# Optimization experiments

Hardware: AMD Instinct MI355X
Metric: run time of the kernel (lower is better)

## Reference

```python
import jax, jax.numpy as jnp
from jax import lax
import numpy as np

D_MODEL = 2048
BATCH = 16
SEQ = 256
DEPTH = 4
DEC_BATCH = 8
DEC_SEQ = 1024

GRID_W = 64
N_AB = (DEPTH + 1) // 2
N_POOL = DEPTH // 2
C_A = D_MODEL // 2
HEAD_A = 64
H_A = C_A // HEAD_A
DECAY_LORA = 64
ICLR_LORA = 64
GATE_LORA = 160
C_B = D_MODEL // 2
HEAD_B = 128
H_B = C_B // HEAD_B
CONV_W = 3
CHUNK = 64
C_PA = 3 * C_A + 2 * DECAY_LORA + 2 * ICLR_LORA + GATE_LORA
C_PB = 4 * C_B + 4 * H_B
C_IN = C_PA + C_PB
POOL_WINDOWS = (2, 4, 8, 16)
N_POOL_GROUPS = 4
C_G = D_MODEL // N_POOL_GROUPS
D_FF = ((8 * D_MODEL + 3 * 256 - 1) // (3 * 256)) * 256
RMS_EPS = 1e-6
GN_EPS = 64e-5


def _rmsnorm(x, w):
    xf = x.astype(jnp.float32)
    y = xf * lax.rsqrt(jnp.mean(xf * xf, -1, keepdims=True) + RMS_EPS)
    return (y * w.astype(jnp.float32)).astype(x.dtype)


def _l2norm(x, eps):
    return x * lax.rsqrt(jnp.sum(x * x, -1, keepdims=True) + eps)


def _from_prev(x, axis):
    pad = [(0, 0)] * x.ndim
    pad[axis] = (1, 0)
    return lax.slice_in_dim(jnp.pad(x, pad), 0, x.shape[axis], axis=axis)


def _from_next(x, axis):
    pad = [(0, 0)] * x.ndim
    pad[axis] = (0, 1)
    return lax.slice_in_dim(jnp.pad(x, pad), 1, x.shape[axis] + 1, axis=axis)


def _token_shift(p, grid):
    b, t, ch = p.shape
    if grid:
        rows = t // GRID_W
        p4 = p.reshape(b, rows, GRID_W, ch // 4, 4)
        s = jnp.stack([_from_prev(p4[..., 0], 2), _from_next(p4[..., 1], 2),
                       _from_prev(p4[..., 2], 1), _from_next(p4[..., 3], 1)], -1)
    else:
        p2 = p.reshape(b, t, ch // 2, 2)
        s = jnp.stack([_from_prev(p2[..., 0], 1), _from_next(p2[..., 1], 1)], -1)
    return s.reshape(b, t, ch)


def _centred_dwconv(x, w):
    t = x.shape[1]
    half = CONV_W // 2
    xp = jnp.pad(x, ((0, 0), (half, CONV_W - 1 - half), (0, 0)))
    return sum(xp[:, j:j + t] * w[j] for j in range(CONV_W))


def _groupnorm_heads(y, w, b):
    mu = jnp.mean(y, -1, keepdims=True)
    var = jnp.mean(jnp.square(y - mu), -1, keepdims=True)
    return (y - mu) * lax.rsqrt(var + GN_EPS) * w + b


def _rwkv7_scan(r, w, k, v, a, bb, s0, reverse):
    def step(S, inp):
        r_t, w_t, k_t, v_t, a_t, b_t = inp
        sa = jnp.einsum('bhvk,bhk->bhv', S, a_t)
        S = S * w_t[:, :, None, :] + sa[..., None] * b_t[:, :, None, :] + v_t[..., None] * k_t[:, :, None, :]
        return S, jnp.einsum('bhvk,bhk->bhv', S, r_t)
    xs = tuple(jnp.moveaxis(z, 1, 0) for z in (r, w, k, v, a, bb))
    S, ys = lax.scan(step, s0, xs, reverse=reverse)
    return jnp.moveaxis(ys, 0, 1), S


def _gdn_chunked(q, k, v, g, beta, s0):
    bn, t, h, dk = q.shape
    dv = v.shape[-1]
    n = t // CHUNK

    def blk(z):
        return jnp.moveaxis(z.reshape(bn, n, CHUNK, *z.shape[2:]), 3, 2)
    q = blk(q) * (dk ** -0.5)
    k = blk(k)
    v = blk(v)
    beta = blk(beta)
    g = jnp.cumsum(blk(g), axis=-1)
    idx = jnp.arange(CHUNK)
    incl = idx[:, None] >= idx[None, :]
    strict = idx[:, None] > idx[None, :]
    decay = jnp.exp(jnp.where(incl, g[..., :, None] - g[..., None, :], -jnp.inf))
    kb = k * beta[..., None]
    lmat = jnp.einsum('bnhik,bnhjk->bnhij', kb, k) * decay * strict
    amat = lmat + jnp.eye(CHUNK, dtype=lmat.dtype)
    rhs = jnp.concatenate([v * beta[..., None], kb * jnp.exp(g)[..., None]], -1)
    sol = lax.linalg.triangular_solve(amat, rhs, left_side=True, lower=True, unit_diagonal=True)
    u, wy = sol[..., :dv], sol[..., dv:]
    attn = jnp.einsum('bnhik,bnhjk->bnhij', q, k) * decay
    qg = q * jnp.exp(g)[..., None]
    g_last = g[..., -1]
    k_dec = k * jnp.exp(g_last[..., None] - g)[..., None]

    def step(S, inp):
        qg_c, w_c, u_c, attn_c, kd_c, gl_c = inp
        v_new = u_c - jnp.einsum('bhck,bhkv->bhcv', w_c, S)
        o = jnp.einsum('bhck,bhkv->bhcv', qg_c, S) + jnp.einsum('bhij,bhjv->bhiv', attn_c, v_new)
        S = S * jnp.exp(gl_c)[..., None, None] + jnp.einsum('bhck,bhcv->bhkv', kd_c, v_new)
        return S, o
    xs = tuple(jnp.moveaxis(z, 1, 0) for z in (qg, wy, u, attn, k_dec, g_last))
    S, o = lax.scan(step, s0, xs)
    o = jnp.transpose(o, (1, 0, 3, 2, 4)).reshape(bn, t, h, dv)
    return o, S


def _mixer_ab(h, grid, s_rwkv0, s_delta0, w_in, w_out, mu, w0, w2, a0, a2, g2, k_k, k_a, r_k,
              ln_w, ln_b, conv_w, a_log, dt_bias, gn_w):
    f32 = jnp.float32
    b, t, _ = h.shape
    p = h @ w_in
    pa = p[..., :C_PA]
    pa = (pa + (_token_shift(pa, grid) - pa) * mu).astype(f32)
    r, k, v, w_lo, a_lo, g_lo = jnp.split(
        pa, [C_A, 2 * C_A, 3 * C_A, 3 * C_A + 2 * DECAY_LORA, 3 * C_A + 2 * DECAY_LORA + 2 * ICLR_LORA], -1)
    w_lo = jnp.tanh(w_lo.reshape(b, t, 2, DECAY_LORA))
    a_lo = a_lo.reshape(b, t, 2, ICLR_LORA)
    w_log = -jax.nn.softplus(-(w0 + jnp.einsum('btdr,drc->btdc', w_lo, w2))) - 0.5
    decay = jnp.exp(-jnp.exp(w_log))
    iclr = jax.nn.sigmoid(a0 + jnp.einsum('btdr,drc->btdc', a_lo, a2))
    gate = jax.nn.sigmoid(g_lo) @ g2

    def heads(z):
        return z.reshape(b, t, H_A, HEAD_A)
    kk = _l2norm(heads(k * k_k), 1e-12)
    rh, vh = heads(r), heads(v)
    lnw, lnb = ln_w.reshape(H_A, HEAD_A), ln_b.reshape(H_A, HEAD_A)
    ys, fin_a = [], []
    for d in range(2):
        k_d = heads(k * (1 + (iclr[:, :, d] - 1) * k_a))
        y_d, s_d = _rwkv7_scan(rh, heads(decay[:, :, d]), k_d, vh, -kk, kk * heads(iclr[:, :, d]),
                               s_rwkv0[:, d].astype(f32), d == 1)
        ys.append(_groupnorm_heads(y_d, lnw, lnb) + jnp.sum(rh * k_d * r_k, -1, keepdims=True) * vh)
        fin_a.append(s_d)
    o_a = (ys[0] + ys[1]).reshape(b, t, C_A) * gate
    pb = p[..., C_PA:]
    qkv = jax.nn.silu(_centred_dwconv(pb[..., :3 * C_B], conv_w)).astype(f32)
    qd, kd, vd = jnp.split(qkv, 3, -1)
    qd = _l2norm(qd.reshape(b, t, H_B, HEAD_B), 1e-6)
    kd = _l2norm(kd.reshape(b, t, H_B, HEAD_B), 1e-6)
    vd = vd.reshape(b, t, H_B, HEAD_B)
    z = pb[..., 3 * C_B:4 * C_B].astype(f32).reshape(b, t, H_B, HEAD_B)
    beta = jax.nn.sigmoid(pb[..., 4 * C_B:4 * C_B + 2 * H_B].astype(f32)).reshape(b, t, 2, H_B)
    alpha = pb[..., 4 * C_B + 2 * H_B:].astype(f32).reshape(b, t, 2, H_B)
    g_log = -jnp.exp(a_log) * jax.nn.softplus(alpha + dt_bias)
    o_f, s_f = _gdn_chunked(qd, kd, vd, g_log[:, :, 0], beta[:, :, 0], s_delta0[:, 0].astype(f32))
    fl = lambda u_: jnp.flip(u_, 1)
    o_r, s_r = _gdn_chunked(fl(qd), fl(kd), fl(vd), fl(g_log[:, :, 1]), fl(beta[:, :, 1]),
                            s_delta0[:, 1].astype(f32))
    o_bd = o_f + fl(o_r)
    o_bd = o_bd * lax.rsqrt(jnp.mean(o_bd * o_bd, -1, keepdims=True) + RMS_EPS) * gn_w * jax.nn.silu(z)
    o_b = o_bd.reshape(b, t, C_B)
    out = jnp.concatenate([o_a, o_b], -1).astype(h.dtype) @ w_out
    return out, jnp.stack(fin_a, 1).astype(h.dtype), jnp.stack([s_f, s_r], 1).astype(h.dtype)


def _multiscale_pool(h, w_pool, scale):
    f32 = jnp.float32
    b, t, _ = h.shape
    hf = h.astype(f32)
    cs = jnp.pad(jnp.cumsum(hf, 1), ((0, 0), (1, 0), (0, 0)))
    pos = jnp.arange(t)
    means = []
    for gi, win in enumerate(POOL_WINDOWS):
        lo = jnp.clip(pos - win // 2, 0, t)
        hi = jnp.clip(pos - win // 2 + win, 0, t)
        cg = cs[..., gi * C_G:(gi + 1) * C_G]
        s = jnp.take(cg, hi, axis=1) - jnp.take(cg, lo, axis=1)
        means.append(s / (hi - lo).astype(f32)[:, None])
    p = jnp.stack(means, 2) - hf.reshape(b, t, N_POOL_GROUPS, C_G)
    y = jnp.einsum('btgc,gce->btge', p, w_pool).reshape(b, t, D_MODEL)
    return (y * scale).astype(h.dtype)


def _swiglu(h, wg, wu, wd):
    return (jax.nn.silu(h @ wg) * (h @ wu)) @ wd


def _trunk(x, cond, grid, s_rwkv0, s_delta0, shared, ab, pool, keep_state):
    mod_w, mod_b, norm_mix_w, norm_ffn_w, norm_final_w, w_gate, w_up, w_down = shared
    pool_w, pool_scale = pool
    cond_act = jax.nn.silu(cond)
    st_r, st_d = [], []
    for l in range(DEPTH):
        mod = (cond_act @ mod_w[l] + mod_b[l]).reshape(cond.shape[0], 1, 6, D_MODEL)
        shift_m, scale_m, gate_m, shift_f, scale_f, gate_f = (mod[:, :, j] for j in range(6))
        h = _rmsnorm(x, norm_mix_w[l]) * (1 + scale_m) + shift_m
        i = l // 2
        if l % 2 == 0:
            out, s_r, s_d = _mixer_ab(h, grid, s_rwkv0[:, i], s_delta0[:, i], *(prm[i] for prm in ab))
            if keep_state:
                st_r.append(s_r)
                st_d.append(s_d)
        else:
            out = _multiscale_pool(h, pool_w[i], pool_scale[i])
        x = x + gate_m * out
        h = _rmsnorm(x, norm_ffn_w[l]) * (1 + scale_f) + shift_f
        x = x + gate_f * _swiglu(h, w_gate[l], w_up[l], w_down[l])
    y = _rmsnorm(x, norm_final_w)
    if keep_state:
        return y, jnp.stack(st_r, 1), jnp.stack(st_d, 1)
    return y, None, None


def setup_inputs(seed: int = 0) -> dict:
    key = jax.random.key(seed)
    ks = iter(jax.random.split(key, 48))
    f32 = jnp.float32
    D = D_MODEL

    def nrm(shape, s):
        return jax.random.normal(next(ks), shape, f32) * s

    def uni(shape, lo, hi):
        return jax.random.uniform(next(ks), shape, f32, minval=lo, maxval=hi)

    dt = jnp.exp(uni((N_AB, 2, H_B), float(np.log(1e-3)), float(np.log(1e-1))))
    return {
        'x_prompt': nrm((BATCH, SEQ, D), 1.0),
        'x_sample': nrm((DEC_BATCH, DEC_SEQ, D), 1.0),
        'state_rwkv': nrm((DEC_BATCH, N_AB, 2, H_A, HEAD_A, HEAD_A), 1.0),
        'state_delta': nrm((DEC_BATCH, N_AB, 2, H_B, HEAD_B, HEAD_B), 0.3),
        'c': nrm((DEC_BATCH, D), 1.0),
        'c_ctx': nrm((D,), 1.0),
        'mod_w': nrm((DEPTH, D, 6 * D), 0.5 * D ** -0.5),
# ... rest of the reference not shown
```

## Files before the change

kernel.hip:

```cpp
#include <hip/hip_runtime.h>
#include <cstdio>
#include <cstdint>

namespace pg8 {
#define PG8_LAS __attribute__((address_space(3)))
typedef unsigned short bf16_t;
typedef short bf16x8 __attribute__((ext_vector_type(8)));
typedef float f32x4 __attribute__((ext_vector_type(4)));
typedef unsigned u32x4 __attribute__((ext_vector_type(4)));
constexpr int BM = 256, BK = 64, HALF = 128, HTB = HALF * BK * 2  , STAGE_BYTES = 8 * HTB, NXCD = 8, WGM = 8;

__host__ __device__ __forceinline__ int lds_byte(int r, int c) { const int st = (r >> 4) * 2 + (c >> 5), rr = r & 15, cc = c & 31, ob = rr * 64 + cc * 2; return st * 1024 + (ob ^ (((ob >> 9) & 1) << 5)); }
__host__ __device__ __forceinline__ void stage_rc(int b, int& R, int& C) { const int st = b / 1024, sb = b % 1024, swz = sb ^ (((sb >> 9) & 1) << 5); R = (st >> 1) * 16 + swz / 64; C = (st & 1) * 32 + (swz % 64) / 2; }
__host__ __device__ __forceinline__ int perm32(int rho) { const int n = rho >> 4, i = rho & 15; return 8 * (i >> 2) + 4 * n + (i & 3); }

struct Unit { int pm, pn; };
struct Gemm { const bf16_t* A; const bf16_t* Bt; int M, N, K, lda, ldb, gsh, gk; };

struct StaticOrder {
    int nM, nN, nwg, G, c;
    __host__ __device__ void init(int M, int N, int G_, int c_) { nM = M / BM; nN = N / BM; nwg = nM * nN; G = G_; c = c_; }
    __host__ __device__ bool next(int i, Unit& u) const {
        const long L = (long)i * G + c; if (L >= nwg) return false;
        int wgid = (int)L; { const int q = nwg / NXCD, r = nwg % NXCD, xcd = wgid % NXCD, off = wgid / NXCD; wgid = (xcd < r ? xcd * (q + 1) : r * (q + 1) + (xcd - r) * q) + off; }
// ... 415 lines not shown
__device__ __forceinline__ void ph_pool(const Args& a) {
    const int tid = opaque_tid(), lane = tid & 63, wave = __builtin_amdgcn_readfirstlane(tid >> 6);
    const int gw = blockIdx.x * NWAVES + wave, NGW = gridDim.x * NWAVES;
    const bf16* H = (const bf16*)(a.ws + WS_H); bf16* O = (bf16*)(a.ws + WS_O);
    for (int m = gw; m < NTOK; m += NGW) {
        const bool samp = m >= NPROMPT; const int T = samp ? 1024 : 256; const int base = samp ? NPROMPT + (((m - NPROMPT) >> 10) << 10) : (m >> 8) << 8; const int t = m - base;
#pragma unroll
        for (int g = 0; g < 4; ++g) {
            const int win = 2 << g; int lo = t - win / 2, hi = lo + win; lo = lo < 0 ? 0 : lo; hi = hi > T ? T : hi;
            const int c = g * 512 + lane * 8;
            float s[8];
#pragma unroll
            for (int e = 0; e < 8; ++e) s[e] = 0.f;
            for (int r = lo; r < hi; ++r) { const v4u w = *(const v4u*)(H + (size_t)(base + r) * D + c);
                s[0] += bflo(w.x); s[1] += bfhi(w.x); s[2] += bflo(w.y); s[3] += bfhi(w.y); s[4] += bflo(w.z); s[5] += bfhi(w.z); s[6] += bflo(w.w); s[7] += bfhi(w.w); }
            const float inv = 1.0f / (float)(hi - lo);
            const v4u w = *(const v4u*)(H + (size_t)m * D + c);
            v4u o; o.x = pk2(s[0] * inv - bflo(w.x), s[1] * inv - bfhi(w.x)); o.y = pk2(s[2] * inv - bflo(w.y), s[3] * inv - bfhi(w.y));
            o.z = pk2(s[4] * inv - bflo(w.z), s[5] * inv - bfhi(w.z)); o.w = pk2(s[6] * inv - bflo(w.w), s[7] * inv - bfhi(w.w));
            *(v4u*)(O + (size_t)m * D + c) = o;
        }
    }
}

typedef short sfrag __attribute__((ext_vector_type(8)));
union Frag { sfrag v; unsigned u[4]; };
typedef __bf16 bf16x2_t __attribute__((ext_vector_type(2)));
__device__ __forceinline__ unsigned cvtpk(float lo, float hi) { const f32x2 v = {lo, hi}; return __builtin_bit_cast(unsigned, __builtin_convertvector(v, bf16x2_t)); }
__device__ __forceinline__ f32x4 mma(const Frag& A, const Frag& B, f32x4 C) { return __builtin_amdgcn_mfma_f32_16x16x32_bf16(A.v, B.v, C, 0, 0, 0); }
__device__ __forceinline__ Frag feed1(f32x4 d0) { Frag f; f.u[0] = cvtpk(d0.x, d0.y); f.u[1] = cvtpk(d0.z, d0.w); f.u[2] = 0u; f.u[3] = 0u; return f; }
__device__ __forceinline__ Frag feed2(f32x4 d0, f32x4 d1) { Frag f; f.u[0] = cvtpk(d0.x, d0.y); f.u[1] = cvtpk(d0.z, d0.w); f.u[2] = cvtpk(d1.x, d1.y); f.u[3] = cvtpk(d1.z, d1.w); return f; }
#define DPP_SHR(x, n, fill) __builtin_bit_cast(float, __builtin_amdgcn_update_dpp(__builtin_bit_cast(int, (float)(fill)), __builtin_bit_cast(int, (float)(x)), 0x110 + (n), 0xf, 0xf, false))
__device__ __forceinline__ float row_scan16(float x) { x += DPP_SHR(x, 1, 0.f); x += DPP_SHR(x, 2, 0.f); x += DPP_SHR(x, 4, 0.f); x += DPP_SHR(x, 8, 0.f); return x; }
__device__ __forceinline__ float lane_get(float x, int src) { return __builtin_bit_cast(float, __builtin_amdgcn_ds_bpermute(src << 2, __builtin_bit_cast(int, x))); }
constexpr f32x4 F4Z = {0.f, 0.f, 0.f, 0.f};
__device__ __forceinline__ f32x4 tri_inv_T(f32x4 dL, f32x4 dLT, f32x4 eye) {
    const Frag fL = feed1(dL), fLT = feed1(dLT);
    const f32x4 L2 = mma(fLT, fL, F4Z), L2T = mma(fL, fLT, F4Z);
    const Frag f2 = feed1(L2), f2T = feed1(L2T);
    const f32x4 L4 = mma(f2T, f2, F4Z), L4T = mma(f2, f2T, F4Z);
    const f32x4 L8 = mma(feed1(L4T), feed1(L4), F4Z);
    const f32x4 R1 = mma(feed1(L2 + eye), feed1(dLT + eye), F4Z);
    const f32x4 R2 = mma(feed1(L4 + eye), feed1(R1), F4Z);
    return mma(feed1(L8 + eye), feed1(R2), F4Z);
}

__device__ __forceinline__ void rwkv_task(const Args& a, int i, int s, int h, int d, int lane, LAS float* wscr) {
    constexpr size_t S1 = (size_t)NTOK * 1024;
    const bf16* RW = (const bf16*)(a.ws + WS_SC);
    float* Y = (float*)(a.ws + WS_Y) + d * S1;
    const int T = s < 16 ? 256 : 1024; const int row0 = s < 16 ? s * 256 : NPROMPT + (s - 16) * 1024;
    const int c = lane & 15, q = lane >> 4;
    f32x4 S[4][4];
    if (s >= 16) { const float* s0 = a.in[I_SRW] + ((((size_t)(s - 16) * 2 + i) * 2 + d) * 16 + h) * 4096;
#pragma unroll
        for (int kt = 0; kt < 4; ++kt)
#pragma unroll
            for (int vt = 0; vt < 4; ++vt) S[kt][vt] = *(const f32x4*)(s0 + (16 * vt + c) * 64 + 16 * kt + 4 * q); }
    else {
#pragma unroll
        for (int kt = 0; kt < 4; ++kt)
#pragma unroll
            for (int vt = 0; vt < 4; ++vt) S[kt][vt] = F4Z; }
    Frag sel[2];
#pragma unroll
    for (int p = 0; p < 2; ++p)
#pragma unroll
        for (int j = 0; j < 4; ++j) { const int e0 = 2 * j - 4 * p; const bool on = ((lane >> 2) & 3) == q && (e0 == (lane & 3) || e0 + 1 == (lane & 3)) && (j >> 1) == p;
            sel[p].u[j] = on ? (((lane & 1) == 0) ? 0x00003F80u : 0x3F800000u) : 0u; }
    bool mlt[4], mle[4]; f32x4 eye;
#pragma unroll
    for (int n = 0; n < 4; ++n) { mlt[n] = (4 * q + n) < c; mle[n] = (4 * q + n) <= c; eye[n] = (4 * q + n) == c ? 1.f : 0.f; }
    const int nch = T >> 4;
    const int kof = (3 + d) * 64, bof = (5 + d) * 64, lof = (7 + d) * 64;
    v2u nr[4], na[4], nk[4], nb[4], nlw[4], nv[4];
    for (int ch = 0; ch < nch; ++ch) {
        { const int tok = d ? T - 1 - (16 * ch + c) : 16 * ch + c; const bf16* rw = RW + ((size_t)(row0 + tok) * 16 + h) * 576 + 4 * q;
#pragma unroll
            for (int g = 0; g < 4; ++g) { nr[g] = *(const v2u*)(rw + 16 * g); na[g] = *(const v2u*)(rw + 64 + 16 * g); nk[g] = *(const v2u*)(rw + kof + 16 * g); nb[g] = *(const v2u*)(rw + bof + 16 * g); nlw[g] = *(const v2u*)(rw + lof + 16 * g); nv[g] = *(const v2u*)(rw + 128 + 16 * g); } }
        Frag f_at[2], f_rt[2], f_bt[2], f_kt[2], f_bh[2], f_kh[2], f_v[2];
#pragma unroll
        for (int g = 0; g < 4; ++g) {
            const int ks = g >> 1, hf = g & 1;
// ... 7 lines not shown
                const float ec = lane_get(E1, (lane & 48) | 15); wscr[(g * 4 + n) * 64 + lane] = ec;
                at[n] = a_[n] * E3; rt[n] = r_[n] * E1; bt[n] = b_[n] * E2; kt[n] = k_[n] * E2; bh[n] = bt[n] * ec; kh[n] = kt[n] * ec;
            }
            f_at[ks].u[2 * hf] = cvtpk(at[0], at[1]); f_at[ks].u[2 * hf + 1] = cvtpk(at[2], at[3]); f_rt[ks].u[2 * hf] = cvtpk(rt[0], rt[1]); f_rt[ks].u[2 * hf + 1] = cvtpk(rt[2], rt[3]);
            f_bt[ks].u[2 * hf] = cvtpk(bt[0], bt[1]); f_bt[ks].u[2 * hf + 1] = cvtpk(bt[2], bt[3]); f_kt[ks].u[2 * hf] = cvtpk(kt[0], kt[1]); f_kt[ks].u[2 * hf + 1] = cvtpk(kt[2], kt[3]);
            f_bh[ks].u[2 * hf] = cvtpk(bh[0], bh[1]); f_bh[ks].u[2 * hf + 1] = cvtpk(bh[2], bh[3]); f_kh[ks].u[2 * hf] = cvtpk(kh[0], kh[1]); f_kh[ks].u[2 * hf + 1] = cvtpk(kh[2], kh[3]);
            f_v[ks].u[2 * hf] = nv[g].x; f_v[ks].u[2 * hf + 1] = nv[g].y;
            __builtin_amdgcn_sched_barrier(0);
        }
        v2u pV[4]; LAS v4u* sBK = (LAS v4u*)(wscr + 1024);
#pragma unroll
        for (int g = 0; g < 4; ++g) { const f32x4 dv = mma(f_v[g >> 1], sel[g & 1], F4Z); pV[g].x = cvtpk(dv.x, dv.y); pV[g].y = cvtpk(dv.z, dv.w);
            const Frag fb = feed2(mma(f_bh[g >> 1], sel[g & 1], F4Z), mma(f_kh[g >> 1], sel[g & 1], F4Z)); sBK[g * 64 + lane] = (v4u){fb.u[0], fb.u[1], fb.u[2], fb.u[3]}; }
        __builtin_amdgcn_sched_barrier(0);
        f32x4 dLab = mma(f_at[1], f_bt[1], mma(f_at[0], f_bt[0], F4Z));
        f32x4 dLabT = mma(f_bt[1], f_at[1], mma(f_bt[0], f_at[0], F4Z));
        f32x4 dLakT = mma(f_kt[1], f_at[1], mma(f_kt[0], f_at[0], F4Z));
        f32x4 dArbT = mma(f_bt[1], f_rt[1], mma(f_bt[0], f_rt[0], F4Z));
        f32x4 dArkT = mma(f_kt[1], f_rt[1], mma(f_kt[0], f_rt[0], F4Z));
#pragma unroll
        for (int n = 0; n < 4; ++n) { dLab[n] = (c < 4 * q + n) ? dLab[n] : 0.f; dLabT[n] = mlt[n] ? dLabT[n] : 0.f; dLakT[n] = mlt[n] ? dLakT[n] : 0.f; dArbT[n] = mle[n] ? dArbT[n] : 0.f; dArkT[n] = mle[n] ? dArkT[n] : 0.f; }
        const Frag fTT = feed1(tri_inv_T(dLab, dLabT, eye)), fLakT = feed1(dLakT), fArbT = feed1(dArbT), fArkT = feed1(dArkT);
        __builtin_amdgcn_sched_barrier(0);
        v2u pSA[4];
        const int tokbase = 16 * ch + 4 * q;
#pragma unroll
        for (int vt = 0; vt < 4; ++vt) {
            const Frag fS0 = feed2(S[0][vt], S[1][vt]), fS1 = feed2(S[2][vt], S[3][vt]); Frag fV; fV.u[0] = pV[vt].x; fV.u[1] = pV[vt].y; fV.u[2] = 0u; fV.u[3] = 0u;
            f32x4 rhs = mma(f_at[1], fS1, mma(f_at[0], fS0, F4Z)); rhs = mma(fLakT, fV, rhs);
            const f32x4 sa = mma(fTT, feed1(rhs), F4Z); pSA[vt].x = cvtpk(sa.x, sa.y); pSA[vt].y = cvtpk(sa.z, sa.w);
            Frag fSA; fSA.u[0] = pSA[vt].x; fSA.u[1] = pSA[vt].y; fSA.u[2] = 0u; fSA.u[3] = 0u;
            f32x4 y = mma(f_rt[1], fS1, mma(f_rt[0], fS0, F4Z)); y = mma(fArbT, fSA, y); y = mma(fArkT, fV, y);
#pragma unroll
            for (int n = 0; n < 4; ++n) { const int t = tokbase + n; const int tok = d ? T - 1 - t : t; Y[(size_t)(row0 + tok) * 1024 + h * 64 + 16 * vt + c] = y[n]; }
            __builtin_amdgcn_sched_barrier(0);
        }
#pragma unroll
        for (int vt = 0; vt < 4; ++vt) { Frag fB; fB.u[0] = pSA[vt].x; fB.u[1] = pSA[vt].y; fB.u[2] = pV[vt].x; fB.u[3] = pV[vt].y;
#pragma unroll
            for (int kt = 0; kt < 4; ++kt) { f32x4 cin;
#pragma unroll
                for (int n = 0; n < 4; ++n) cin[n] = S[kt][vt][n] * wscr[(kt * 4 + n) * 64 + lane];
                const v4u w = sBK[kt * 64 + lane]; Frag fbk; fbk.u[0] = w.x; fbk.u[1] = w.y; fbk.u[2] = w.z; fbk.u[3] = w.w;
                S[kt][vt] = mma(fbk, fB, cin); } }
    }
    if (s < 16) { float* so = a.out + OUT_SRW + ((((size_t)s * 2 + i) * 2 + d) * 16 + h) * 4096;
#pragma unroll
        for (int kt = 0; kt < 4; ++kt)
#pragma unroll
            for (int vt = 0; vt < 4; ++vt) *(f32x4*)(so + (16 * vt + c) * 64 + 16 * kt + 4 * q) = S[kt][vt]; }
}

__device__ __forceinline__ Frag scale_frag(const Frag& x, float sc) { Frag f;
#pragma unroll
    for (int j = 0; j < 4; ++j) f.u[j] = cvtpk(bflo(x.u[j]) * sc, bfhi(x.u[j]) * sc);
    return f; }
__device__ __forceinline__ void gdn_task(const Args& a, int i, int s, int h, int d, int vb, int lane, LAS float* wscr) {
    constexpr size_t S1 = (size_t)NTOK * 1024;
    const bf16* GD = (const bf16*)(a.ws + WS_SC) + 9 * S1;
    const float* BETA = (const float*)(a.ws + WS_SMALL) + (size_t)NTOK * 32; const float* GG = BETA + (size_t)NTOK * 16;
    float* O = (float*)(a.ws + WS_Y) + 2 * S1 + d * S1;
    const int T = s < 16 ? 256 : 1024; const int row0 = s < 16 ? s * 256 : NPROMPT + (s - 16) * 1024;
    const int c = lane & 15, q = lane >> 4;
    f32x4 S[8][2];
    if (s >= 16) { const float* s0 = a.in[I_SDL] + ((((size_t)(s - 16) * 2 + i) * 2 + d) * 8 + h) * 16384 + 32 * vb + c;
#pragma unroll
        for (int kt = 0; kt < 8; ++kt)
#pragma unroll
            for (int vt = 0; vt < 2; ++vt)
#pragma unroll
                for (int n = 0; n < 4; ++n) S[kt][vt][n] = s0[(16 * kt + 4 * q + n) * 128 + 16 * vt]; }
    else {
#pragma unroll
        for (int kt = 0; kt < 8; ++kt) { S[kt][0] = F4Z; S[kt][1] = F4Z; } }
    Frag sel[2];
#pragma unroll
    for (int p = 0; p < 2; ++p)
#pragma unroll
        for (int j = 0; j < 4; ++j) { const int e0 = 2 * j - 4 * p; const bool on = ((lane >> 2) & 3) == q && (e0 == (lane & 3) || e0 + 1 == (lane & 3)) && (j >> 1) == p;
            sel[p].u[j] = on ? (((lane & 1) == 0) ? 0x00003F80u : 0x3F800000u) : 0u; }
    f32x4 eye;
#pragma unroll
    for (int n = 0; n < 4; ++n) eye[n] = (4 * q + n) == c ? 1.f : 0.f;
    const int nch = T >> 4;
    Frag nk[4], nq[4], nv; float nbeta, ng;
    { const int tok = d ? T - 1 - c : c; const size_t row = row0 + tok; const bf16* gd = GD + (row * 8 + h) * 384 + 4 * q;
#pragma unroll
        for (int ks = 0; ks < 4; ++ks) { const v2u k0 = *(const v2u*)(gd + 128 + 32 * ks), k1 = *(const v2u*)(gd + 128 + 32 * ks + 16), q0 = *(const v2u*)(gd + 32 * ks), q1 = *(const v2u*)(gd + 32 * ks + 16);
            nk[ks].u[0] = k0.x; nk[ks].u[1] = k0.y; nk[ks].u[2] = k1.x; nk[ks].u[3] = k1.y; nq[ks].u[0] = q0.x; nq[ks].u[1] = q0.y; nq[ks].u[2] = q1.x; nq[ks].u[3] = q1.y; }
        { const v2u v0 = *(const v2u*)(gd + 256 + 32 * vb), v1 = *(const v2u*)(gd + 256 + 32 * vb + 16); nv.u[0] = v0.x; nv.u[1] = v0.y; nv.u[2] = v1.x; nv.u[3] = v1.y; }
        nbeta = BETA[row * 16 + d * 8 + h]; ng = GG[row * 16 + d * 8 + h]; }
    for (int ch = 0; ch < nch; ++ch) {
        const float beta = nbeta, gl = ng;
        const float G = row_scan16(gl); const float GC = lane_get(G, (lane & 48) | 15);
// ... 2 lines not shown
        for (int n = 0; n < 4; ++n) { Grow[n] = lane_get(G, (lane & 48) | (4 * q + n)); Brow[n] = lane_get(beta, (lane & 48) | (4 * q + n)); }
        const float eG = __builtin_amdgcn_exp2f(G), eGCG = __builtin_amdgcn_exp2f(GC - G), eGC = __builtin_amdgcn_exp2f(GC);
        f32x4 dKK = F4Z, dKQ = F4Z;
#pragma unroll
        for (int ks = 0; ks < 4; ++ks) { dKK = mma(nk[ks], nk[ks], dKK); dKQ = mma(nk[ks], nq[ks], dKQ); }
        f32x4 dL, dLT, dAtT;
#pragma unroll
        for (int n = 0; n < 4; ++n) { const int r = 4 * q + n;
            const float eij = __builtin_amdgcn_exp2f(fminf(Grow[n] - G, 0.f)), eji = __builtin_amdgcn_exp2f(fminf(G - Grow[n], 0.f));
            dL[n] = (c < r) ? -Brow[n] * dKK[n] * eij : 0.f;
            dLT[n] = (r < c) ? -beta * dKK[n] * eji : 0.f;
            dAtT[n] = (r <= c) ? dKQ[n] * eji * 0.08838834764831845f : 0.f; }
        const Frag fTT = feed1(tri_inv_T(dL, dLT, eye)), fAtT = feed1(dAtT);
        f32x4 dV[2]; dV[0] = mma(nv, sel[0], F4Z); dV[1] = mma(nv, sel[1], F4Z);
        LAS v2u* sKd = (LAS v2u*)wscr;
#pragma unroll
        for (int ks = 0; ks < 4; ++ks) { const Frag kd = scale_frag(nk[ks], eGCG); const f32x4 t0 = mma(kd, sel[0], F4Z), t1 = mma(kd, sel[1], F4Z);
            sKd[(2 * ks) * 64 + lane] = (v2u){cvtpk(t0.x, t0.y), cvtpk(t0.z, t0.w)}; sKd[(2 * ks + 1) * 64 + lane] = (v2u){cvtpk(t1.x, t1.y), cvtpk(t1.z, t1.w)}; }
        Frag fX[4], fQg[4];
#pragma unroll
        for (int ks = 0; ks < 4; ++ks) { fX[ks] = scale_frag(nk[ks], beta * eG); fQg[ks] = scale_frag(nq[ks], eG * 0.08838834764831845f); }
        const int tokbase = 16 * ch + 4 * q;
#pragma unroll
        for (int vt = 0; vt < 2; ++vt) {
            f32x4 M = F4Z, o = F4Z;
#pragma unroll
            for (int ks = 0; ks < 4; ++ks) { const Frag fS = feed2(S[2 * ks][vt], S[2 * ks + 1][vt]); M = mma(fX[ks], fS, M); o = mma(fQg[ks], fS, o); }
            f32x4 rhs;
#pragma unroll
            for (int n = 0; n < 4; ++n) rhs[n] = Brow[n] * dV[vt][n] - M[n];
            const Frag fVn = feed1(mma(fTT, feed1(rhs), F4Z));
            o = mma(fAtT, fVn, o);
#pragma unroll
            for (int n = 0; n < 4; ++n) { const int t = tokbase + n; const int tok = d ? T - 1 - t : t; O[(size_t)(row0 + tok) * 1024 + h * 128 + 32 * vb + 16 * vt + c] = o[n]; }
#pragma unroll
            for (int kt = 0; kt < 8; ++kt) { const v2u w = sKd[kt * 64 + lane]; Frag fK; fK.u[0] = w.x; fK.u[1] = w.y; fK.u[2] = 0u; fK.u[3] = 0u; S[kt][vt] = mma(fK, fVn, S[kt][vt] * eGC); }
        }
        asm volatile("" ::: "memory");
        { const int chn = ch + 1 < nch ? ch + 1 : ch; const int tok = d ? T - 1 - (16 * chn + c) : 16 * chn + c; const size_t row = row0 + tok; const bf16* gd = GD + (row * 8 + h) * 384 + 4 * q;
#pragma unroll
            for (int ks = 0; ks < 4; ++ks) { const v2u k0 = *(const v2u*)(gd + 128 + 32 * ks), k1 = *(const v2u*)(gd + 128 + 32 * ks + 16), q0 = *(const v2u*)(gd + 32 * ks), q1 = *(const v2u*)(gd + 32 * ks + 16);
                nk[ks].u[0] = k0.x; nk[ks].u[1] = k0.y; nk[ks].u[2] = k1.x; nk[ks].u[3] = k1.y; nq[ks].u[0] = q0.x; nq[ks].u[1] = q0.y; nq[ks].u[2] = q1.x; nq[ks].u[3] = q1.y; }
            { const v2u v0 = *(const v2u*)(gd + 256 + 32 * vb), v1 = *(const v2u*)(gd + 256 + 32 * vb + 16); nv.u[0] = v0.x; nv.u[1] = v0.y; nv.u[2] = v1.x; nv.u[3] = v1.y; }
            nbeta = BETA[row * 16 + d * 8 + h]; ng = GG[row * 16 + d * 8 + h]; }
    }
    if (s < 16) { float* so = a.out + OUT_SDL + ((((size_t)s * 2 + i) * 2 + d) * 8 + h) * 16384 + 32 * vb + c;
#pragma unroll
        for (int kt = 0; kt < 8; ++kt)
#pragma unroll
            for (int vt = 0; vt < 2; ++vt)
#pragma unroll
                for (int n = 0; n < 4; ++n) so[(16 * kt + 4 * q + n) * 128 + 16 * vt] = S[kt][vt][n]; }
}
__device__ __forceinline__ void ph_scan(const Args& a, LAS unsigned char* lds, int i) {
    const int tid = opaque_tid(), lane = tid & 63, wave = __builtin_amdgcn_readfirstlane(tid >> 6);
    LAS float* wscr = (LAS float*)(lds + wave * 8192);
    const int G = gridDim.x;
    for (int task = wave * G + blockIdx.x; task < 2304; task += NWAVES * G) {
        if (task >= 256 && task < 512) { const int t = task - 256; rwkv_task(a, i, 16 + (t >> 5), (t & 31) >> 1, t & 1, lane, wscr); }
        else if (task >= 1024 && task < 1536) { const int t = task - 1024; rwkv_task(a, i, t >> 5, (t & 31) >> 1, t & 1, lane, wscr); }
    }
    asm volatile("" ::: "memory");
    for (int task = wave * G + blockIdx.x; task < 2304; task += NWAVES * G) {
        if (task < 256 || task >= 1536) { const int t = task < 256 ? task : task - 1536 + 256; const int s = t >> 6, r = t & 63; gdn_task(a, i, s, r >> 3, (r >> 2) & 1, r & 3, lane, wscr); }
        else if (task >= 512 && task < 1024) { const int t = task - 512; const int s = 16 + (t >> 6), r = t & 63; gdn_task(a, i, s, r >> 3, (r >> 2) & 1, r & 3, lane, wscr); }
    }
}
__device__ __forceinline__ void tok_info(int m, bool& samp, int& T, int& t) { samp = m >= NPROMPT; T = samp ? 1024 : 256; t = samp ? ((m - NPROMPT) & 1023) : (m & 255); }
__device__ __forceinline__ void shift_nb(bool samp, int T, int t, int n, int& dt, bool& valid) {
    if (!samp) { if (n & 1) { dt = 1; valid = t + 1 < T; } else { dt = -1; valid = t > 0; } }
    else { const int col = t & 63, row = t >> 6;
        if (n == 0) { dt = -1; valid = col > 0; } else if (n == 1) { dt = 1; valid = col < 63; } else if (n == 2) { dt = -64; valid = row > 0; } else { dt = 64; valid = row < 15; } }
}
constexpr int LA_LD = 424;
__device__ __forceinline__ void ph_prep(const Args& a, LAS unsigned char* lds, int i) {
    const int tid = opaque_tid(), lane = tid & 63, wave = __builtin_amdgcn_readfirstlane(tid >> 6);
    const int c = lane & 15, q = lane >> 4;
    const bf16* P = (const bf16*)(a.ws + WS_P);
    bf16* RW = (bf16*)(a.ws + WS_SC); constexpr size_t S1 = (size_t)NTOK * 1024;
    bf16* GD = RW + 9 * S1; float* GT = (float*)(RW + 12 * S1);
    float* BON = (float*)(a.ws + WS_SMALL); float* BETA = BON + (size_t)NTOK * 32; float* GG = BETA + (size_t)NTOK * 16;
    const float* MU = a.in[I_MU] + i * CPA;
    const bf16* W2T = (const bf16*)(a.ws + WS_LORA) + (size_t)i * 2 * 1024 * 64;
    const bf16* A2T = (const bf16*)(a.ws + WS_LORA) + (size_t)4 * 1024 * 64 + (size_t)i * 2 * 1024 * 64;
    const bf16* G2T = (const bf16*)(a.ws + WS_LORA) + (size_t)8 * 1024 * 64 + (size_t)i * 1024 * 160;
    LAS bf16* la = (LAS bf16*)lds;
    LAS float* lpar = (LAS float*)(lds + 40960);
    LAS float* lcw = (LAS float*)(lds + 40960 + 40960);
    for (int idx = tid; idx < 10 * 1024; idx += NTHR) { const int p = idx >> 10, ch = idx & 1023;
// ... 80 lines not shown
            const bool hp = t > 0, hn = t + 1 < T;
            float sqk[2] = {0.f, 0.f};
#pragma unroll
            for (int pass = 0; pass < 2; ++pass) {
                float scl[2] = {1.f, 1.f};
                if (pass == 1) { sqk[0] += __shfl_xor(sqk[0], 16); sqk[0] += __shfl_xor(sqk[0], 32); sqk[1] += __shfl_xor(sqk[1], 16); sqk[1] += __shfl_xor(sqk[1], 32);
                    scl[0] = 1.0f / sqrtf(sqk[0] + 1e-6f); scl[1] = 1.0f / sqrtf(sqk[1] + 1e-6f); }
#pragma unroll
                for (int part = 0; part < 3; ++part) {
                    if (pass == 0 && part == 2) continue;
                    bf16* dst = GD + ((size_t)m * 8 + hd) * 384 + part * 128 + 4 * q; const float sc = part < 2 ? scl[part] : 1.f; float acc = 0.f;
#pragma unroll 4
                    for (int g = 0; g < 8; ++g) { const int ch = part * 1024 + hd * 128 + 16 * g + 4 * q; const bf16* pp = P + (size_t)m * PW + PC_GDN + ch;
                        const v2u x1 = *(const v2u*)pp; v2u x0 = {0u, 0u}, x2 = {0u, 0u}; if (hp) x0 = *(const v2u*)(pp - PW); if (hn) x2 = *(const v2u*)(pp + PW);
                        const f32x4 c0 = *(const LAS f32x4*)(lcw + ch), c1 = *(const LAS f32x4*)(lcw + 3072 + ch), c2 = *(const LAS f32x4*)(lcw + 2 * 3072 + ch);
                        float val[4];
                        val[0] = siluf_(bflo(x0.x) * c0[0] + bflo(x1.x) * c1[0] + bflo(x2.x) * c2[0]); val[1] = siluf_(bfhi(x0.x) * c0[1] + bfhi(x1.x) * c1[1] + bfhi(x2.x) * c2[1]);
                        val[2] = siluf_(bflo(x0.y) * c0[2] + bflo(x1.y) * c1[2] + bflo(x2.y) * c2[2]); val[3] = siluf_(bfhi(x0.y) * c0[3] + bfhi(x1.y) * c1[3] + bfhi(x2.y) * c2[3]);
                        if (pass == 0) acc += (val[0] * val[0] + val[1] * val[1]) + (val[2] * val[2] + val[3] * val[3]);
                        else *(v2u*)(dst + 16 * g) = (v2u){cvtpk(val[0] * sc, val[1] * sc), cvtpk(val[2] * sc, val[3] * sc)}; }
                    if (pass == 0) sqk[part] = acc;
                }
            }
        }
        for (int idx = tid; idx < 48 * 16; idx += NTHR) { const int tt = idx >> 4, dh = idx & 15; const int m = m0 + tt;
            BETA[(size_t)m * 16 + dh] = sigmoidf_(bf2f(P[(size_t)m * PW + PC_BETA + dh]));
            GG[(size_t)m * 16 + dh] = -1.4426950409f * __expf(a.in[I_ALOG][i * 16 + dh]) * softplusf_(bf2f(P[(size_t)m * PW + PC_ALPHA + dh]) + a.in[I_DTB][i * 16 + dh]); }
        __syncthreads();
    }
}
__device__ __forceinline__ void ph_post(const Args& a, int i) {
    const int tid = opaque_tid(), lane = tid & 63, wave = __builtin_amdgcn_readfirstlane(tid >> 6);
    const int gw = blockIdx.x * NWAVES + wave, NGW = gridDim.x * NWAVES;
    const bf16* SC = (const bf16*)(a.ws + WS_SC); constexpr size_t S1 = (size_t)NTOK * 1024;
    const float* GT = (const float*)(SC + 12 * S1); const float* Y = (const float*)(a.ws + WS_Y); const float* OG = Y + 2 * S1;
    const float* BON = (const float*)(a.ws + WS_SMALL); const bf16* P = (const bf16*)(a.ws + WS_P); bf16* O = (bf16*)(a.ws + WS_O);
    const float* lnw = a.in[I_LNW] + i * 1024; const float* lnb = a.in[I_LNB] + i * 1024; const float* gnw = a.in[I_GNW] + i * 128;
    for (int m = gw; m < NTOK; m += NGW) {
        for (int h = 0; h < 16; ++h) { const size_t o = (size_t)m * 1024 + h * 64 + lane; const float v = bf2f(SC[((size_t)m * 16 + h) * 576 + 128 + lane]); float acc = 0.f;
#pragma unroll
            for (int d = 0; d < 2; ++d) { const float y = Y[d * S1 + o]; const float mu = wave_sum(y) * (1.0f / 64.0f); const float dy = y - mu; const float var = wave_sum(dy * dy) * (1.0f / 64.0f);
                acc += dy * (1.0f / sqrtf(var + GN_EPS)) * lnw[h * 64 + lane] + lnb[h * 64 + lane] + BON[((size_t)m * 2 + d) * 16 + h] * v; }
            O[(size_t)m * D + h * 64 + lane] = (bf16)f2bf(acc * GT[o]); }
        for (int h = 0; h < 8; ++h) { float ov[2]; float ss = 0.f;
#pragma unroll
            for (int e = 0; e < 2; ++e) { const size_t o = (size_t)m * 1024 + h * 128 + lane + 64 * e; ov[e] = OG[o] + OG[S1 + o]; ss += ov[e] * ov[e]; }
            const float rs = 1.0f / sqrtf(wave_sum(ss) * (1.0f / 128.0f) + RMS_EPS);
#pragma unroll
            for (int e = 0; e < 2; ++e) { const int j = lane + 64 * e; const float z = bf2f(P[(size_t)m * PW + PC_Z + h * 128 + j]);
                O[(size_t)m * D + 1024 + h * 128 + j] = (bf16)f2bf(ov[e] * rs * gnw[j] * siluf_(z)); } }
    }
}

constexpr int PH_PER_LAYER = 9, N_PHASES = 2 + 4 * PH_PER_LAYER;
__host__ __device__ inline bool phase_exists(int ph) { if (ph == 0 || ph == N_PHASES - 1) return true; const int l = (ph - 1) / PH_PER_LAYER, k = (ph - 1) % PH_PER_LAYER; return (l & 1) ? !(k == 2 || k == 3 || k == 4) : true; }

#define RUN(ph) (a.ph_lo <= (ph) && (ph) < a.ph_hi)
#define SEAM(ph) do { if ((ph) + 1 < a.ph_hi) xcd_barrier(bar); } while (0)
#define SEAMX(ph) xcd_barrier(bar)
template <int L> __device__ __forceinline__ void run_layer(const Args& a, LAS unsigned char* lds, const XcdBarrier& bar) {
    constexpr int l = L, pb = 1 + PH_PER_LAYER * L, i = L >> 1;
    const int G = gridDim.x, bx = blockIdx.x;
    bf16* H = (bf16*)(a.ws + WS_H); bf16* O = (bf16*)(a.ws + WS_O); bf16* P = (bf16*)(a.ws + WS_P);
    const float* modl = (const float*)(a.ws + WS_MOD) + (size_t)l * 9 * 12288;
    if (RUN(pb + 0)) { ph_norm(a, l, 0); SEAM(pb + 0); }
#ifdef DUP_NORM
    if (RUN(pb + 0)) { ph_norm(a, l, 0); SEAMX(pb + 0); }
#endif
    if constexpr ((L & 1) == 0) {
        if (RUN(pb + 1)) { pg8::Gemm g{H, (const bf16*)(a.ws + WS_WIN) + (size_t)i * PW * 2048, NTOK, PW, 2048, 2048, 2048, 0, 0}; pg8::StaticOrder S; S.init(NTOK, PW, G, bx);
            pg8::EpiBf16 E{P, PW}; pg8::gemm_phase<pg8::EpiBf16, pg8::StaticOrder, true, true>(lds, g, S, E); SEAM(pb + 1); }
#ifdef DUP_GIN
        if (RUN(pb + 1)) { pg8::Gemm g{H, (const bf16*)(a.ws + WS_WIN) + (size_t)i * PW * 2048, NTOK, PW, 2048, 2048, 2048, 0, 0}; pg8::StaticOrder S; S.init(NTOK, PW, G, bx);
            pg8::EpiBf16 E{P, PW}; pg8::gemm_phase<pg8::EpiBf16, pg8::StaticOrder, true, true>(lds, g, S, E); SEAMX(pb + 1); }
#endif
        if (RUN(pb + 2)) { ph_prep(a, lds, i); SEAM(pb + 2); }
#ifdef DUP_PREP
        if (RUN(pb + 2)) { ph_prep(a, lds, i); SEAMX(pb + 2); }
#endif
        if (RUN(pb + 3)) { ph_scan(a, lds, i); SEAM(pb + 3); }
#ifdef DUP_SCAN
        if (RUN(pb + 3)) { ph_scan(a, lds, i); SEAMX(pb + 3); }
#endif
// ... 79 lines not shown
```

Measured before the change: 6.657 ms.

## Fuse RWKV group-norm into scan epilogue and store scan outputs as bf16

The RWKV scan task now stages each chunk's outputs in LDS, computes per-token per-head group-norm statistics with DPP row reductions, and writes the normalized, bonus-added result as bf16. DeltaNet scan outputs are also stored as bf16 instead of fp32. The post phase becomes a vectorized 8-wide pass that sums the forward/backward contributions and applies the gates, using row_sum16 for the RMS norm. The aim is to halve intermediate traffic and remove the per-head wave reductions in ph_post. In exchange it uses more LDS per wave (12KB instead of 8KB), which may lower occupancy, and normalizes fwd and bwd separately before rounding to bf16, which costs some precision.

Measured after the change: 6.489 ms. 2.5% less time.

```diff
diff --git a/kernel.hip b/kernel.hip
--- a/kernel.hip
+++ b/kernel.hip
@@ -471,6 +471,8 @@
 __device__ __forceinline__ Frag feed2(f32x4 d0, f32x4 d1) { Frag f; f.u[0] = cvtpk(d0.x, d0.y); f.u[1] = cvtpk(d0.z, d0.w); f.u[2] = cvtpk(d1.x, d1.y); f.u[3] = cvtpk(d1.z, d1.w); return f; }
 #define DPP_SHR(x, n, fill) __builtin_bit_cast(float, __builtin_amdgcn_update_dpp(__builtin_bit_cast(int, (float)(fill)), __builtin_bit_cast(int, (float)(x)), 0x110 + (n), 0xf, 0xf, false))
 __device__ __forceinline__ float row_scan16(float x) { x += DPP_SHR(x, 1, 0.f); x += DPP_SHR(x, 2, 0.f); x += DPP_SHR(x, 4, 0.f); x += DPP_SHR(x, 8, 0.f); return x; }
+#define DPP_ROR(x, n) __builtin_bit_cast(float, __builtin_amdgcn_update_dpp(0, __builtin_bit_cast(int, (float)(x)), 0x120 + (n), 0xf, 0xf, false))
+__device__ __forceinline__ float row_sum16(float x) { x += DPP_ROR(x, 8); x += DPP_ROR(x, 4); x += DPP_ROR(x, 2); x += DPP_ROR(x, 1); return x; }
 __device__ __forceinline__ float lane_get(float x, int src) { return __builtin_bit_cast(float, __builtin_amdgcn_ds_bpermute(src << 2, __builtin_bit_cast(int, x))); }
 constexpr f32x4 F4Z = {0.f, 0.f, 0.f, 0.f};
 __device__ __forceinline__ f32x4 tri_inv_T(f32x4 dL, f32x4 dLT, f32x4 eye) {
@@ -487,7 +489,9 @@
 __device__ __forceinline__ void rwkv_task(const Args& a, int i, int s, int h, int d, int lane, LAS float* wscr) {
     constexpr size_t S1 = (size_t)NTOK * 1024;
     const bf16* RW = (const bf16*)(a.ws + WS_SC);
-    float* Y = (float*)(a.ws + WS_Y) + d * S1;
+    bf16* YS = (bf16*)(a.ws + WS_Y) + d * S1;
+    const float* BON = (const float*)(a.ws + WS_SMALL);
+    const float* lnw = a.in[I_LNW] + i * 1024 + h * 64; const float* lnb = a.in[I_LNB] + i * 1024 + h * 64;
     const int T = s < 16 ? 256 : 1024; const int row0 = s < 16 ? s * 256 : NPROMPT + (s - 16) * 1024;
     const int c = lane & 15, q = lane >> 4;
     f32x4 S[4][4];
@@ -561,7 +565,7 @@
             Frag fSA; fSA.u[0] = pSA[vt].x; fSA.u[1] = pSA[vt].y; fSA.u[2] = 0u; fSA.u[3] = 0u;
             f32x4 y = mma(f_rt[1], fS1, mma(f_rt[0], fS0, F4Z)); y = mma(fArbT, fSA, y); y = mma(fArkT, fV, y);
 #pragma unroll
-            for (int n = 0; n < 4; ++n) { const int t = tokbase + n; const int tok = d ? T - 1 - t : t; Y[(size_t)(row0 + tok) * 1024 + h * 64 + 16 * vt + c] = y[n]; }
+            for (int n = 0; n < 4; ++n) wscr[2048 + (vt * 4 + n) * 64 + lane] = y[n];
             __builtin_amdgcn_sched_barrier(0);
         }
 #pragma unroll
@@ -572,6 +576,24 @@
                 for (int n = 0; n < 4; ++n) cin[n] = S[kt][vt][n] * wscr[(kt * 4 + n) * 64 + lane];
                 const v4u w = sBK[kt * 64 + lane]; Frag fbk; fbk.u[0] = w.x; fbk.u[1] = w.y; fbk.u[2] = w.z; fbk.u[3] = w.w;
                 S[kt][vt] = mma(fbk, fB, cin); } }
+        __builtin_amdgcn_sched_barrier(0);
+        {
+            float s1[4] = {0.f, 0.f, 0.f, 0.f}, s2[4] = {0.f, 0.f, 0.f, 0.f};
+#pragma unroll
+            for (int vt = 0; vt < 4; ++vt)
+#pragma unroll
+                for (int n = 0; n < 4; ++n) { const float yv = wscr[2048 + (vt * 4 + n) * 64 + lane]; s1[n] += yv; s2[n] += yv * yv; }
+            float mean[4], rs[4], bon[4]; size_t orow[4];
+#pragma unroll
+            for (int n = 0; n < 4; ++n) { const float m1 = row_sum16(s1[n]) * (1.0f / 64.0f), m2 = row_sum16(s2[n]) * (1.0f / 64.0f); mean[n] = m1; rs[n] = 1.0f / sqrtf(fmaxf(m2 - m1 * m1, 0.f) + GN_EPS);
+                const int t = tokbase + n; const int tok = d ? T - 1 - t : t; orow[n] = (size_t)(row0 + tok); bon[n] = BON[(orow[n] * 2 + d) * 16 + h]; }
+#pragma unroll
+            for (int vt = 0; vt < 4; ++vt) { const float lw_ = lnw[16 * vt + c], lb_ = lnb[16 * vt + c];
+                const float vv[4] = {bflo(pV[vt].x), bfhi(pV[vt].x), bflo(pV[vt].y), bfhi(pV[vt].y)};
+#pragma unroll
+                for (int n = 0; n < 4; ++n) { const float yv = wscr[2048 + (vt * 4 + n) * 64 + lane];
+                    YS[orow[n] * 1024 + h * 64 + 16 * vt + c] = (bf16)f2bf((yv - mean[n]) * rs[n] * lw_ + lb_ + bon[n] * vv[n]); } }
+        }
     }
     if (s < 16) { float* so = a.out + OUT_SRW + ((((size_t)s * 2 + i) * 2 + d) * 16 + h) * 4096;
 #pragma unroll
@@ -588,7 +610,7 @@
     constexpr size_t S1 = (size_t)NTOK * 1024;
     const bf16* GD = (const bf16*)(a.ws + WS_SC) + 9 * S1;
     const float* BETA = (const float*)(a.ws + WS_SMALL) + (size_t)NTOK * 32; const float* GG = BETA + (size_t)NTOK * 16;
-    float* O = (float*)(a.ws + WS_Y) + 2 * S1 + d * S1;
+    bf16* O = (bf16*)(a.ws + WS_Y) + 2 * S1 + d * S1;
     const int T = s < 16 ? 256 : 1024; const int row0 = s < 16 ? s * 256 : NPROMPT + (s - 16) * 1024;
     const int c = lane & 15, q = lane >> 4;
     f32x4 S[8][2];
@@ -657,7 +679,7 @@
             const Frag fVn = feed1(mma(fTT, feed1(rhs), F4Z));
             o = mma(fAtT, fVn, o);
 #pragma unroll
-            for (int n = 0; n < 4; ++n) { const int t = tokbase + n; const int tok = d ? T - 1 - t : t; O[(size_t)(row0 + tok) * 1024 + h * 128 + 32 * vb + 16 * vt + c] = o[n]; }
+            for (int n = 0; n < 4; ++n) { const int t = tokbase + n; const int tok = d ? T - 1 - t : t; O[(size_t)(row0 + tok) * 1024 + h * 128 + 32 * vb + 16 * vt + c] = (bf16)f2bf(o[n]); }
 #pragma unroll
             for (int kt = 0; kt < 8; ++kt) { const v2u w = sKd[kt * 64 + lane]; Frag fK; fK.u[0] = w.x; fK.u[1] = w.y; fK.u[2] = 0u; fK.u[3] = 0u; S[kt][vt] = mma(fK, fVn, S[kt][vt] * eGC); }
         }
@@ -679,7 +701,7 @@
 }
 __device__ __forceinline__ void ph_scan(const Args& a, LAS unsigned char* lds, int i) {
     const int tid = opaque_tid(), lane = tid & 63, wave = __builtin_amdgcn_readfirstlane(tid >> 6);
-    LAS float* wscr = (LAS float*)(lds + wave * 8192);
+    LAS float* wscr = (LAS float*)(lds + wave * 12288);
     const int G = gridDim.x;
     for (int task = wave * G + blockIdx.x; task < 2304; task += NWAVES * G) {
         if (task >= 256 && task < 512) { const int t = task - 256; rwkv_task(a, i, 16 + (t >> 5), (t & 31) >> 1, t & 1, lane, wscr); }
@@ -826,23 +848,32 @@
 __device__ __forceinline__ void ph_post(const Args& a, int i) {
     const int tid = opaque_tid(), lane = tid & 63, wave = __builtin_amdgcn_readfirstlane(tid >> 6);
     const int gw = blockIdx.x * NWAVES + wave, NGW = gridDim.x * NWAVES;
-    const bf16* SC = (const bf16*)(a.ws + WS_SC); constexpr size_t S1 = (size_t)NTOK * 1024;
-    const float* GT = (const float*)(SC + 12 * S1); const float* Y = (const float*)(a.ws + WS_Y); const float* OG = Y + 2 * S1;
-    const float* BON = (const float*)(a.ws + WS_SMALL); const bf16* P = (const bf16*)(a.ws + WS_P); bf16* O = (bf16*)(a.ws + WS_O);
-    const float* lnw = a.in[I_LNW] + i * 1024; const float* lnb = a.in[I_LNB] + i * 1024; const float* gnw = a.in[I_GNW] + i * 128;
+    constexpr size_t S1 = (size_t)NTOK * 1024;
+    const float* GT = (const float*)((const bf16*)(a.ws + WS_SC) + 12 * S1); const bf16* YS = (const bf16*)(a.ws + WS_Y); const bf16* OG = YS + 2 * S1;
+    const bf16* P = (const bf16*)(a.ws + WS_P); bf16* O = (bf16*)(a.ws + WS_O);
+    const float* gnw = a.in[I_GNW] + i * 128;
     for (int m = gw; m < NTOK; m += NGW) {
-        for (int h = 0; h < 16; ++h) { const size_t o = (size_t)m * 1024 + h * 64 + lane; const float v = bf2f(SC[((size_t)m * 16 + h) * 576 + 128 + lane]); float acc = 0.f;
-#pragma unroll
-            for (int d = 0; d < 2; ++d) { const float y = Y[d * S1 + o]; const float mu = wave_sum(y) * (1.0f / 64.0f); const float dy = y - mu; const float var = wave_sum(dy * dy) * (1.0f / 64.0f);
-                acc += dy * (1.0f / sqrtf(var + GN_EPS)) * lnw[h * 64 + lane] + lnb[h * 64 + lane] + BON[((size_t)m * 2 + d) * 16 + h] * v; }
-            O[(size_t)m * D + h * 64 + lane] = (bf16)f2bf(acc * GT[o]); }
-        for (int h = 0; h < 8; ++h) { float ov[2]; float ss = 0.f;
-#pragma unroll
-            for (int e = 0; e < 2; ++e) { const size_t o = (size_t)m * 1024 + h * 128 + lane + 64 * e; ov[e] = OG[o] + OG[S1 + o]; ss += ov[e] * ov[e]; }
-            const float rs = 1.0f / sqrtf(wave_sum(ss) * (1.0f / 128.0f) + RMS_EPS);
-#pragma unroll
-            for (int e = 0; e < 2; ++e) { const int j = lane + 64 * e; const float z = bf2f(P[(size_t)m * PW + PC_Z + h * 128 + j]);
-                O[(size_t)m * D + 1024 + h * 128 + j] = (bf16)f2bf(ov[e] * rs * gnw[j] * siluf_(z)); } }
+#pragma unroll
+        for (int j = 0; j < 2; ++j) { const int ch = j * 512 + lane * 8; const size_t o = (size_t)m * 1024 + ch;
+            const v4u y0 = *(const v4u*)(YS + o), y1 = *(const v4u*)(YS + S1 + o); const f32x4 g0 = *(const f32x4*)(GT + o), g1 = *(const f32x4*)(GT + o + 4);
+            v4u w; w.x = pk2((bflo(y0.x) + bflo(y1.x)) * g0.x, (bfhi(y0.x) + bfhi(y1.x)) * g0.y); w.y = pk2((bflo(y0.y) + bflo(y1.y)) * g0.z, (bfhi(y0.y) + bfhi(y1.y)) * g0.w);
+            w.z = pk2((bflo(y0.z) + bflo(y1.z)) * g1.x, (bfhi(y0.z) + bfhi(y1.z)) * g1.y); w.w = pk2((bflo(y0.w) + bflo(y1.w)) * g1.z, (bfhi(y0.w) + bfhi(y1.w)) * g1.w);
+            *(v4u*)(O + (size_t)m * D + ch) = w; }
+#pragma unroll
+        for (int j = 0; j < 2; ++j) { const int ch = j * 512 + lane * 8; const size_t o = (size_t)m * 1024 + ch;
+            const v4u o0 = *(const v4u*)(OG + o), o1 = *(const v4u*)(OG + S1 + o), zz = *(const v4u*)(P + (size_t)m * PW + PC_Z + ch);
+            const f32x4 w0 = *(const f32x4*)(gnw + (ch & 127)), w1 = *(const f32x4*)(gnw + (ch & 127) + 4);
+            float ov[8] = {bflo(o0.x) + bflo(o1.x), bfhi(o0.x) + bfhi(o1.x), bflo(o0.y) + bflo(o1.y), bfhi(o0.y) + bfhi(o1.y), bflo(o0.z) + bflo(o1.z), bfhi(o0.z) + bfhi(o1.z), bflo(o0.w) + bflo(o1.w), bfhi(o0.w) + bfhi(o1.w)};
+            const float zv[8] = {bflo(zz.x), bfhi(zz.x), bflo(zz.y), bfhi(zz.y), bflo(zz.z), bfhi(zz.z), bflo(zz.w), bfhi(zz.w)};
+            const float gw8[8] = {w0.x, w0.y, w0.z, w0.w, w1.x, w1.y, w1.z, w1.w};
+            float ss = 0.f;
+#pragma unroll
+            for (int e = 0; e < 8; ++e) ss += ov[e] * ov[e];
+            const float rs = 1.0f / sqrtf(row_sum16(ss) * (1.0f / 128.0f) + RMS_EPS);
+#pragma unroll
+            for (int e = 0; e < 8; ++e) ov[e] = ov[e] * rs * gw8[e] * siluf_(zv[e]);
+            v4u w; w.x = pk2(ov[0], ov[1]); w.y = pk2(ov[2], ov[3]); w.z = pk2(ov[4], ov[5]); w.w = pk2(ov[6], ov[7]);
+            *(v4u*)(O + (size_t)m * D + 1024 + ch) = w; }
     }
 }
 
```
